# Optimization experiments

Hardware: AMD Instinct MI355X
Metric: run time of the kernel (lower is better)

The kernel has to match this reference:

```python
"""One inference step of a hybrid streaming encoder layer stack (DEPTH layers).

Each layer uses parallel head groups (Hymba-style) with sandwich RMSNorm:
  hn = RMSNorm(x); z = hn @ w_in  (one combined projection, columns split into
  [rglru gate | rglru input | gmlp u | gmlp v]);
  mixer A: causal depthwise conv (width 4) + RG-LRU over 8 block-diagonal heads, * gelu(gate);
  mixer B: gMLP spatial gating over 4 head groups, chunks of 128 positions, chunk-causal
           (64-frame blocks) masked 128x128 position-mixing matrix per head group;
  per-group output RMSNorm, concat, single output projection w_o, post-RMSNorm, residual add;
  channel mixer: up-projection -> causal depthwise conv (width 3) -> GeGLU -> down-projection,
  pre/post RMSNorm, residual add.

Inputs:
  x_prompt       (BATCH, SEQ, D_MODEL)       first SEQ frames of new streams (positions 0..SEQ-1)
  x_sample       (DEC_BATCH, DEC_SEQ, D_MODEL) next frames of running streams (positions PAST_LEN..)
  state_lru_h    (DEPTH, DEC_BATCH, D_A)     RG-LRU hidden state after PAST_LEN frames
  state_lru_conv (DEPTH, DEC_BATCH, 3, D_A)  last 3 pre-conv RG-LRU input rows
  state_ffn_conv (DEPTH, DEC_BATCH, 2, 2*D_FF) last 2 up-projected FFN rows
  weights with a leading DEPTH axis.
Outputs (tuple):
  y_prompt              (BATCH, SEQ, D_MODEL)
  y_sample              (DEC_BATCH, DEC_SEQ, D_MODEL)
  new_lru_h_prompt      (DEPTH, BATCH, D_A)
  new_lru_conv_prompt   (DEPTH, BATCH, 3, D_A)
  new_ffn_conv_prompt   (DEPTH, BATCH, 2, 2*D_FF)
  new_lru_h_sample      (DEPTH, DEC_BATCH, D_A)
  new_lru_conv_sample   (DEPTH, DEC_BATCH, 3, D_A)
  new_ffn_conv_sample   (DEPTH, DEC_BATCH, 2, 2*D_FF)
  new_gmlp_v_sample     (DEPTH, DEC_BATCH, DEC_SEQ, D_B)  normalised v rows of the new 128-chunk
"""
import jax, jax.numpy as jnp
from jax import lax

D_MODEL = 1024
BATCH = 8
SEQ = 2048
DEPTH = 1
DEC_BATCH = 16
DEC_SEQ = 64

CHUNK = 64
D_MIX = D_MODEL
D_A = D_MIX // 2
D_B = D_MIX - D_A
A_HEADS = 8
A_HEAD_DIM = D_A // A_HEADS
B_HEADS = 4
B_HEAD_DIM = D_B // B_HEADS
GMLP_CHUNK = 128
LRU_CONV = 4
LRU_C = 8.0
D_FF = 3 * D_MODEL
FFN_CONV = 3
D_IN = 2 * D_A + 2 * D_B
EPS = 1e-6


def rmsnorm(x, g):
    xf = x.astype(jnp.float32)
    y = xf * lax.rsqrt(jnp.mean(xf * xf, axis=-1, keepdims=True) + EPS) * g.astype(jnp.float32)
    return y.astype(x.dtype)


def layernorm(x, g, b):
    xf = x.astype(jnp.float32)
    mu = jnp.mean(xf, axis=-1, keepdims=True)
    var = jnp.mean(jnp.square(xf - mu), axis=-1, keepdims=True)
    y = (xf - mu) * lax.rsqrt(var + EPS) * g.astype(jnp.float32) + b.astype(jnp.float32)
    return y.astype(x.dtype)


def causal_dwconv(x, prev, w, b):
    """x (B,T,C), prev (B,K-1,C) earlier rows, w (K,C), b (C). Returns y and new last K-1 rows."""
    k = w.shape[0]
    t = x.shape[1]
    xp = jnp.concatenate([prev.astype(x.dtype), x], axis=1)
    y = b
    for j in range(k):
        y = y + xp[:, j:j + t] * w[j]
    return y.astype(x.dtype), xp[:, xp.shape[1] - (k - 1):]


def rg_lru(x, h0, w_r, b_r, w_i, b_i, lam, reset_first):
    """x (B,T,D_A) conv output, h0 (B,D_A). Per-token linear recurrence via associative scan."""
    bsz, t, _ = x.shape
    xf = x.astype(jnp.float32)
    xh = xf.reshape(bsz, t, A_HEADS, A_HEAD_DIM)
    r = jax.nn.sigmoid(jnp.einsum('bthd,hde->bthe', xh, w_r.astype(jnp.float32)).reshape(bsz, t, D_A) + b_r)
    i = jax.nn.sigmoid(jnp.einsum('bthd,hde->bthe', xh, w_i.astype(jnp.float32)).reshape(bsz, t, D_A) + b_i)
    log_a = -LRU_C * r * jax.nn.softplus(-lam.astype(jnp.float32))
    a = jnp.exp(log_a)
    mult = jnp.sqrt(-jnp.expm1(2.0 * log_a))
    if reset_first:
        mult = mult.at[:, 0].set(1.0)
    bterm = mult * (i * xf)
    bterm = bterm.at[:, 0].add(a[:, 0] * h0.astype(jnp.float32))

    def combine(c1, c2):
        a1, b1 = c1
        a2, b2 = c2
        return a1 * a2, a2 * b1 + b2

    _, h = lax.associative_scan(combine, (a, bterm), axis=1)
    return h.astype(x.dtype), h[:, -1].astype(x.dtype)


def spatial_gate(u, vn, w_s, b_s):
    """u, vn (B,T,D_B); T starts at a 128-chunk boundary; T multiple of 128 or T < 128."""
    bsz, t, _ = vn.shape
    l = min(t, GMLP_CHUNK)
    n = t // l
    vh = vn.reshape(bsz, n, l, B_HEADS, B_HEAD_DIM)
    blk = jnp.arange(l) // CHUNK
    mask = blk[:, None] >= blk[None, :]
    w = jnp.where(mask[None], w_s[:, :l, :l], 0.0)
    s = jnp.einsum('hij,bcjhd->bcihd', w, vh) + b_s[:, :l].T[None, None, :, :, None]
    return (u * s.reshape(bsz, t, D_B)).astype(u.dtype)


def layer(x, h0, conv_prev, ffn_prev, reset_first,
          g_pre1, w_in, w_conv_a, b_conv_a, w_r, b_r, w_i, b_i, lam, g_out_a,
          g_v, b_v, w_s, b_s, g_out_b, w_o, g_post1,
          g_pre2, w_up, w_conv_f, b_conv_f, w_down, g_post2):
    hn = rmsnorm(x, g_pre1)
    z = hn @ w_in
    gate_a = z[..., :D_A]
    xa = z[..., D_A:2 * D_A]
    u = z[..., 2 * D_A:2 * D_A + D_B]
    v = z[..., 2 * D_A + D_B:]
    xa_c, new_conv = causal_dwconv(xa, conv_prev, w_conv_a, b_conv_a)
    h, h_last = rg_lru(xa_c, h0, w_r, b_r, w_i, b_i, lam, reset_first)
    ya = rmsnorm(h * jax.nn.gelu(gate_a), g_out_a)
    vn = layernorm(v, g_v, b_v)
    yb = rmsnorm(spatial_gate(u, vn, w_s, b_s), g_out_b)
    mix = jnp.concatenate([ya, yb], axis=-1) @ w_o
    x = x + rmsnorm(mix, g_post1)
    hn2 = rmsnorm(x, g_pre2)
    up = hn2 @ w_up
    upc, new_ffn = causal_dwconv(up, ffn_prev, w_conv_f, b_conv_f)
    f = (jax.nn.gelu(upc[..., :D_FF]) * upc[..., D_FF:]) @ w_down
    x = x + rmsnorm(f, g_post2)
    return x, h_last, new_conv, new_ffn, vn


def setup_inputs(seed: int = 0) -> dict:
    key = jax.random.key(seed)
    ks = iter(jax.random.split(key, 40))
    nrm = lambda shape, s: jax.random.normal(next(ks), shape, jnp.float32) * s
    gain = lambda shape: 1.0 + nrm(shape, 0.05)
    a_base = jax.random.uniform(next(ks), (DEPTH, D_A), jnp.float32, 0.9, 0.999)
    a_root = a_base ** (1.0 / LRU_C)
    lam = jnp.log(a_root) - jnp.log1p(-a_root)
    return {
        "x_prompt": nrm((BATCH, SEQ, D_MODEL), 1.0),
        "x_sample": nrm((DEC_BATCH, DEC_SEQ, D_MODEL), 1.0),
        "state_lru_h": nrm((DEPTH, DEC_BATCH, D_A), 0.5),
        "state_lru_conv": nrm((DEPTH, DEC_BATCH, LRU_CONV - 1, D_A), 1.0),
        "state_ffn_conv": nrm((DEPTH, DEC_BATCH, FFN_CONV - 1, 2 * D_FF), 1.0),
        "g_pre1": gain((DEPTH, D_MODEL)),
        "w_in": nrm((DEPTH, D_MODEL, D_IN), D_MODEL ** -0.5),
        "w_conv_a": nrm((DEPTH, LRU_CONV, D_A), LRU_CONV ** -0.5),
        "b_conv_a": nrm((DEPTH, D_A), 0.02),
        "w_r": nrm((DEPTH, A_HEADS, A_HEAD_DIM, A_HEAD_DIM), A_HEAD_DIM ** -0.5),
        "b_r": nrm((DEPTH, D_A), 0.02),
        "w_i": nrm((DEPTH, A_HEADS, A_HEAD_DIM, A_HEAD_DIM), A_HEAD_DIM ** -0.5),
        "b_i": nrm((DEPTH, D_A), 0.02),
        "lam": lam,
        "g_out_a": gain((DEPTH, D_A)),
        "g_v": gain((DEPTH, D_B)),
        "b_v": nrm((DEPTH, D_B), 0.02),
        "w_s": nrm((DEPTH, B_HEADS, GMLP_CHUNK, GMLP_CHUNK), GMLP_CHUNK ** -0.5),
        "b_s": gain((DEPTH, B_HEADS, GMLP_CHUNK)),
        "g_out_b": gain((DEPTH, D_B)),
        "w_o": nrm((DEPTH, D_MIX, D_MODEL), D_MIX ** -0.5),
        "g_post1": gain((DEPTH, D_MODEL)),
        "g_pre2": gain((DEPTH, D_MODEL)),
        "w_up": nrm((DEPTH, D_MODEL, 2 * D_FF), D_MODEL ** -0.5),
        "w_conv_f": nrm((DEPTH, FFN_CONV, 2 * D_FF), FFN_CONV ** -0.5),
        "b_conv_f": nrm((DEPTH, 2 * D_FF), 0.02),
        "w_down": nrm((DEPTH, D_FF, D_MODEL), D_FF ** -0.5),
        "g_post2": gain((DEPTH, D_MODEL)),
    }


def reference(x_prompt, x_sample, state_lru_h, state_lru_conv, state_ffn_conv,
              g_pre1, w_in, w_conv_a, b_conv_a, w_r, b_r, w_i, b_i, lam, g_out_a,
              g_v, b_v, w_s, b_s, g_out_b, w_o, g_post1,
              g_pre2, w_up, w_conv_f, b_conv_f, w_down, g_post2):
    bp = x_prompt.shape[0]
    xp, xs = x_prompt, x_sample
    hp_l, cp_l, fp_l, hs_l, cs_l, fs_l, vs_l = [], [], [], [], [], [], []
    for l in range(DEPTH):
        w = (g_pre1[l], w_in[l], w_conv_a[l], b_conv_a[l], w_r[l], b_r[l], w_i[l], b_i[l], lam[l],
             g_out_a[l], g_v[l], b_v[l], w_s[l], b_s[l], g_out_b[l], w_o[l], g_post1[l],
             g_pre2[l], w_up[l], w_conv_f[l], b_conv_f[l], w_down[l], g_post2[l])
        h0_p = jnp.zeros((bp, D_A), xp.dtype)
        conv0_p = jnp.zeros((bp, LRU_CONV - 1, D_A), xp.dtype)
        ffn0_p = jnp.zeros((bp, FFN_CONV - 1, 2 * D_FF), xp.dtype)
        xp, hp, cp, fp, _ = layer(xp, h0_p, conv0_p, ffn0_p, True, *w)
        xs, hs, cs, fs, vs = layer(xs, state_lru_h[l], state_lru_conv[l], state_ffn_conv[l], False, *w)
        hp_l.append(hp); cp_l.append(cp); fp_l.append(fp)
        hs_l.append(hs); cs_l.append(cs); fs_l.append(fs); vs_l.append(vs)
    return (xp, xs,
            jnp.stack(hp_l), jnp.stack(cp_l), jnp.stack(fp_l),
            jnp.stack(hs_l), jnp.stack(cs_l), jnp.stack(fs_l), jnp.stack(vs_l))
```

## Files before the change

### kernel.hip

```cpp
#include <hip/hip_runtime.h>
#include <cstdio>
#include <cstdint>
namespace pg8 {
#define PG8_LAS __attribute__((address_space(3)))
typedef unsigned short bf16_t;
typedef short bf16x8 __attribute__((ext_vector_type(8)));
typedef float f32x4 __attribute__((ext_vector_type(4)));
typedef unsigned u32x4 __attribute__((ext_vector_type(4)));
constexpr int BM = 256, BK = 64, HALF = 128, HTB = HALF * BK * 2  , STAGE_BYTES = 8 * HTB, NXCD = 8, WGM = 8;

__host__ __device__ __forceinline__ int lds_byte(int r, int c) { const int st = (r >> 4) * 2 + (c >> 5), rr = r & 15, cc = c & 31, ob = rr * 64 + cc * 2; return st * 1024 + (ob ^ (((ob >> 9) & 1) << 5)); }
__host__ __device__ __forceinline__ void stage_rc(int b, int& R, int& C) { const int st = b / 1024, sb = b % 1024, swz = sb ^ (((sb >> 9) & 1) << 5); R = (st >> 1) * 16 + swz / 64; C = (st & 1) * 32 + (swz % 64) / 2; }
__host__ __device__ __forceinline__ int perm32(int rho) { const int n = rho >> 4, i = rho & 15; return 8 * (i >> 2) + 4 * n + (i & 3); }

struct Unit { int pm, pn; };
struct Gemm { const bf16_t* A; const bf16_t* Bt; int M, N, K; };

struct StaticOrder {
    int nM, nN, nwg, G, c;
    __host__ __device__ void init(int M, int N, int G_, int c_) { nM = M / BM; nN = N / BM; nwg = nM * nN; G = G_; c = c_; }
    __host__ __device__ bool next(int i, Unit& u) const {
        const long L = (long)i * G + c; if (L >= nwg) return false;
        int wgid = (int)L; { const int q = nwg / NXCD, r = nwg % NXCD, xcd = wgid % NXCD, off = wgid / NXCD; wgid = (xcd < r ? xcd * (q + 1) : r * (q + 1) + (xcd - r) * q) + off; }
        const int nig = WGM * nN, gid = wgid / nig, fm = gid * WGM, gsz = (nM - fm) < WGM ? (nM - fm) : WGM;
        u.pm = fm + ((wgid % nig) % gsz); u.pn = (wgid % nig) / gsz; return true;
    }
    __device__ __forceinline__ void a_ready(const Unit&) const {}
    __device__ __forceinline__ void done(const Unit&) const {}
};

__device__ __forceinline__ unsigned cvt_pk_bf16(float lo, float hi) { unsigned r; asm volatile("v_cvt_pk_bf16_f32 %0, %1, %2" : "=v"(r) : "v"(lo), "v"(hi)); return r; }
typedef float f32x2 __attribute__((ext_vector_type(2)));
__device__ __forceinline__ f32x2 gelu_pk(f32x2 v) {
    const f32x2 av = __builtin_elementwise_abs(v), d = av * 0.2316418882f + 1.0f;
    f32x2 t; t.x = __builtin_amdgcn_rcpf(d.x); t.y = __builtin_amdgcn_rcpf(d.y);
    f32x2 q = t * 0.5307027145f + (-0.7265760135f); q = q * t + 0.7107068705f; q = q * t + (-0.142248368f); q = q * t + 0.127414796f; q = q * t;
    const f32x2 s = (v * v) * (-0.72134752044f);
    f32x2 e; e.x = __builtin_amdgcn_exp2f(s.x); e.y = __builtin_amdgcn_exp2f(s.y);
    const f32x2 m = v * (q * e), r = v - m;
    f32x2 o; o.x = v.x < 0.f ? m.x : r.x; o.y = v.y < 0.f ? m.y : r.y; return o;
}

template <int ACT  > struct EpiBf16 {
    static constexpr bool PERM = true, AFTER_DRAIN = false; static_assert(ACT == 0 || ACT == 1, "EpiBf16: ACT is 0 (none) or 1 (gelu_pk)");
    bf16_t* O; int ldc; const float* bias; int split_cols; size_t split_stride; float scale0;
    __device__ __forceinline__ void operator()(const f32x4 (&acc)[2][2][4][2], const Unit& u, int wr, int wc, int fr, int fq) const {
        const int row0 = u.pm * BM + wr * 64 + fr; int colt = u.pn * BM; bf16_t* base = O;
        float sc = 1.f; if (split_cols) { const int t = colt / split_cols; base += (size_t)t * split_stride; colt -= t * split_cols; if (t == 0) sc = scale0; }
        const int col0 = colt + wc * 32 + 8 * fq, bcol0 = u.pn * BM + wc * 32 + 8 * fq;
        f32x4 bv[2][2];
#pragma unroll
        for (int bj = 0; bj < 2; ++bj)
#pragma unroll
            for (int n = 0; n < 2; ++n) bv[bj][n] = bias ? *(const f32x4*)(bias + bcol0 + bj * HALF + 4 * n) : (f32x4){0.f, 0.f, 0.f, 0.f};
#pragma unroll
        for (int ai = 0; ai < 2; ++ai)
#pragma unroll
            for (int m = 0; m < 4; ++m) { bf16_t* rowp = base + (size_t)(row0 + ai * HALF + m * 16) * ldc + col0;
#pragma unroll
                for (int bj = 0; bj < 2; ++bj) { f32x4 v0 = acc[ai][bj][m][0] + bv[bj][0], v1 = acc[ai][bj][m][1] + bv[bj][1];
                    if (ACT == 1) { f32x2 a = gelu_pk((f32x2){v0[0], v0[1]}), b = gelu_pk((f32x2){v0[2], v0[3]}), c = gelu_pk((f32x2){v1[0], v1[1]}), d = gelu_pk((f32x2){v1[2], v1[3]});
                        v0 = (f32x4){a.x, a.y, b.x, b.y}; v1 = (f32x4){c.x, c.y, d.x, d.y}; }
                    v0 = v0 * sc; v1 = v1 * sc; u32x4 w; w.x = cvt_pk_bf16(v0[0], v0[1]); w.y = cvt_pk_bf16(v0[2], v0[3]); w.z = cvt_pk_bf16(v1[0], v1[1]); w.w = cvt_pk_bf16(v1[2], v1[3]);
                    *(u32x4*)(rowp + bj * HALF) = w; } }
    }
};
struct EpiF32 {
    static constexpr bool PERM = false, AFTER_DRAIN = false;
    float* C; int ldc; const float* bias;
    __device__ __forceinline__ void operator()(const f32x4 (&acc)[2][2][4][2], const Unit& u, int wr, int wc, int fr, int fq) const {
        const int row0 = u.pm * BM + wr * 64 + fr, col0 = u.pn * BM + wc * 32 + 4 * fq;
        f32x4 bv[2][2];
#pragma unroll
        for (int bj = 0; bj < 2; ++bj)
#pragma unroll
            for (int n = 0; n < 2; ++n) bv[bj][n] = bias ? *(const f32x4*)(bias + col0 + bj * HALF + n * 16) : (f32x4){0.f, 0.f, 0.f, 0.f};
#pragma unroll
        for (int ai = 0; ai < 2; ++ai)
#pragma unroll
            for (int m = 0; m < 4; ++m) { float* rowp = C + (size_t)(row0 + ai * HALF + m * 16) * ldc + col0;
#pragma unroll
                for (int bj = 0; bj < 2; ++bj)
#pragma unroll
                    for (int n = 0; n < 2; ++n) *(f32x4*)(rowp + bj * HALF + n * 16) = acc[ai][bj][m][n] + bv[bj][n]; }
    }
};
__device__ __forceinline__ float dpp_shr1(float old, float src) { return __builtin_bit_cast(float, __builtin_amdgcn_update_dpp(__builtin_bit_cast(int, old), __builtin_bit_cast(int, src), 0x111, 0xf, 0xf, false)); }
__device__ __forceinline__ float dpp_shr2(float old, float src) { return __builtin_bit_cast(float, __builtin_amdgcn_update_dpp(__builtin_bit_cast(int, old), __builtin_bit_cast(int, src), 0x112, 0xf, 0xf, false)); }
__device__ __forceinline__ float dpp_ror1(float src) { return __builtin_bit_cast(float, __builtin_amdgcn_update_dpp(0, __builtin_bit_cast(int, src), 0x121, 0xf, 0xf, false)); }
__device__ __forceinline__ float dpp_ror2(float src) { return __builtin_bit_cast(float, __builtin_amdgcn_update_dpp(0, __builtin_bit_cast(int, src), 0x122, 0xf, 0xf, false)); }
__device__ __forceinline__ float gelu_tanh(float x) {
    const float t = x * x, inner = x * (2.302208198f + 0.102943240f * t);
    return x * __builtin_amdgcn_rcpf(1.0f + __builtin_amdgcn_exp2f(-inner));
}
__device__ __forceinline__ f32x4 bf4_to_f4(const bf16_t* p) { const unsigned long long w = *(const unsigned long long*)p;
    return (f32x4){__builtin_bit_cast(float, (unsigned)(w << 16)), __builtin_bit_cast(float, (unsigned)w & 0xffff0000u), __builtin_bit_cast(float, (unsigned)(w >> 32) << 16), __builtin_bit_cast(float, (unsigned)(w >> 32) & 0xffff0000u)}; }

struct EpiConvGeglu {
    static constexpr bool PERM = true, AFTER_DRAIN = false;
    bf16_t* HB;
    const bf16_t* UB;
    const float* state;
    const float* wcv;
    const float* bcv;
    float* out_p;
    float* out_s;
    __device__ __forceinline__ void operator()(const f32x4 (&acc)[2][2][4][2], const Unit& u, int wr, int wc, int fr, int fq) const {
        const int cgb = u.pn * 128 + wc * 32 + 8 * fq;
        const int npb = u.pn * 256 + wc * 32 + 8 * fq;
#pragma unroll
        for (int n = 0; n < 2; ++n) {
            const int cg = cgb + 4 * n;
            const f32x4 w0g = *(const f32x4*)(wcv + cg), w1g = *(const f32x4*)(wcv + 6144 + cg), w2g = *(const f32x4*)(wcv + 12288 + cg), bg = *(const f32x4*)(bcv + cg);
            const f32x4 w0v = *(const f32x4*)(wcv + 3072 + cg), w1v = *(const f32x4*)(wcv + 6144 + 3072 + cg), w2v = *(const f32x4*)(wcv + 12288 + 3072 + cg), bv = *(const f32x4*)(bcv + 3072 + cg);
#pragma unroll
            for (int ai = 0; ai < 2; ++ai) {
                const int r0 = u.pm * BM + ai * HALF + wr * 64;
                f32x4 c1g, c2g, c1v, c2v;
                if (r0 >= 16384) { const float* st = state + (size_t)((r0 - 16384) >> 6) * 2 * 6144;
                    c2g = *(const f32x4*)(st + cg); c1g = *(const f32x4*)(st + 6144 + cg); c2v = *(const f32x4*)(st + 3072 + cg); c1v = *(const f32x4*)(st + 6144 + 3072 + cg); }
                else if ((r0 & 2047) == 0) { c1g = c2g = c1v = c2v = (f32x4){0.f, 0.f, 0.f, 0.f}; }
                else { const bf16_t* ub = UB + (size_t)(2 * (r0 >> 6)) * 6144 + npb + 4 * n;
                    c2g = bf4_to_f4(ub); c1g = bf4_to_f4(ub + 6144); c2v = bf4_to_f4(ub + 128); c1v = bf4_to_f4(ub + 6144 + 128); }
#pragma unroll
                for (int m = 0; m < 4; ++m) {
                    const f32x4 xg = acc[ai][0][m][n], xv = acc[ai][1][m][n];
                    f32x4 o1g, o2g, o1v, o2v;
                    if (m == 0) { o1g = c1g; o1v = c1v; o2g = (fr == 0) ? c2g : c1g; o2v = (fr == 0) ? c2v : c1v; }
                    else { const f32x4 pg = acc[ai][0][m > 0 ? m - 1 : 0][n], pv = acc[ai][1][m > 0 ? m - 1 : 0][n];
#pragma unroll
                        for (int e = 0; e < 4; ++e) { o1g[e] = dpp_ror1(pg[e]); o2g[e] = dpp_ror2(pg[e]); o1v[e] = dpp_ror1(pv[e]); o2v[e] = dpp_ror2(pv[e]); } }
                    float res[4];
#pragma unroll
                    for (int e = 0; e < 4; ++e) {
                        const float g1 = dpp_shr1(o1g[e], xg[e]), g2 = dpp_shr2(o2g[e], xg[e]);
                        const float v1 = dpp_shr1(o1v[e], xv[e]), v2 = dpp_shr2(o2v[e], xv[e]);
                        const float cgv = bg[e] + w0g[e] * g2 + w1g[e] * g1 + w2g[e] * xg[e];
                        const float cvv = bv[e] + w0v[e] * v2 + w1v[e] * v1 + w2v[e] * xv[e];
                        res[e] = gelu_tanh(cgv) * cvv;
                    }
                    typedef unsigned u32x2v __attribute__((ext_vector_type(2)));
                    u32x2v w; w.x = cvt_pk_bf16(res[0], res[1]); w.y = cvt_pk_bf16(res[2], res[3]);
                    *(u32x2v*)(HB + (size_t)(r0 + 16 * m + fr) * 3072 + cg) = w;
                }
                const bool smp = r0 >= 16384;
                if ((smp || (((r0 + 64) & 2047) == 0)) && fr >= 14) {
                    float* o = (smp ? out_s + (size_t)((r0 - 16384) >> 6) * 2 * 6144 : out_p + (size_t)(r0 >> 11) * 2 * 6144) + (fr - 14) * 6144;
                    *(f32x4*)(o + cg) = acc[ai][0][3][n]; *(f32x4*)(o + 3072 + cg) = acc[ai][1][3][n];
                }
            }
        }
    }
};
template <class Epi, class Sched, bool ALIGN_EPI = false, bool SP2 = false>
__device__ __forceinline__ void gemm_phase(PG8_LAS unsigned char* lds, const Gemm g, const Sched& S, const Epi& E) {
    const int tid = threadIdx.x, wid = __builtin_amdgcn_readfirstlane(tid >> 6), lane = tid & 63, wr = wid >> 2, wc = wid & 3, fr = lane & 15, fq = lane >> 4;
    const int K = g.K, nt = K / BK;
    unsigned voffA[2], voffB[2];
#pragma unroll
    for (int i = 0; i < 2; ++i) { int R, C; stage_rc(tid * 16 + i * 8192, R, C); const int Rb = Epi::PERM ? ((R & ~31) + perm32(R & 31)) : R;
        voffA[i] = (unsigned)(R * K + C) * 2u; voffB[i] = (unsigned)(Rb * K + C) * 2u; }
    const size_t kstep = (size_t)(BK * 2);
    const size_t hstep = (size_t)HALF * K * 2;
    const size_t tstep = 2 * hstep;
    const unsigned ldsw = (unsigned)wid * 1024u;
    const int aoff = lds_byte(wr * 64 + fr, fq * 8), boff = lds_byte(wc * 32 + fr, fq * 8);
#define PG8_SA(b, h) (((b) * 2 + (h)) * HTB)
#define PG8_SB(b, h) ((4 + (b) * 2 + (h)) * HTB)
#define PG8_STAGE(bufoff, gbase, voff) do { _Pragma("unroll") for (int _i = 0; _i < 2; ++_i) \
        __builtin_amdgcn_global_load_lds((const unsigned*)((const char*)(gbase) + (voff)[_i]), (PG8_LAS unsigned*)(lds + (bufoff) + ldsw + _i * 8192), 16, 0, 0); } while (0)
#define PG8_LDA(dst, b, h) do { _Pragma("unroll") for (int m = 0; m < 4; ++m) _Pragma("unroll") for (int k = 0; k < 2; ++k) dst[m][k] = *(const PG8_LAS bf16x8*)(lds + PG8_SA(b, h) + aoff + m * 2048 + k * 1024); } while (0)
#define PG8_LDB(dst, b, h) do { _Pragma("unroll") for (int n = 0; n < 2; ++n) _Pragma("unroll") for (int k = 0; k < 2; ++k) dst[n][k] = *(const PG8_LAS bf16x8*)(lds + PG8_SB(b, h) + boff + n * 2048 + k * 1024); } while (0)
#define PG8_MMA(ai, bj, At, Bt) do { __builtin_amdgcn_s_setprio(1); _Pragma("unroll") for (int m = 0; m < 4; ++m) _Pragma("unroll") for (int n = 0; n < 2; ++n) _Pragma("unroll") for (int k = 0; k < 2; ++k) \
        acc[ai][bj][m][n] = __builtin_amdgcn_mfma_f32_16x16x32_bf16(Bt[n][k], At[m][k], acc[ai][bj][m][n], 0, 0, 0); __builtin_amdgcn_s_setprio(0); } while (0)
#define PG8_WAIT_V(n) asm volatile("s_waitcnt vmcnt(" #n ")" ::: "memory")
#define PG8_WAIT_L(n) asm volatile("s_waitcnt lgkmcnt(" #n ")" ::: "memory")
#define PG8_BAR __builtin_amdgcn_s_barrier()
#define PG8_SCHED __builtin_amdgcn_sched_barrier(0)
    Unit cur, nxt; int ui = 0;
    if (!S.next(0, cur)) return;
    f32x4 acc[2][2][4][2];
#pragma unroll
    for (int a = 0; a < 2; ++a)
#pragma unroll
        for (int b = 0; b < 2; ++b)
#pragma unroll
            for (int m = 0; m < 4; ++m)
#pragma unroll
                for (int n = 0; n < 2; ++n) acc[a][b][m][n] = (f32x4){0.f, 0.f, 0.f, 0.f};
    bf16x8 At[4][2], B0[2][2], B1[2][2];
    const char* cA = (const char*)g.A + (size_t)cur.pm * tstep; const char* cB = (const char*)g.Bt + (size_t)cur.pn * tstep;
    S.a_ready(cur);
    if constexpr (SP2) {
        PG8_STAGE(PG8_SB(0, 0), cB, voffB); PG8_STAGE(PG8_SB(0, 1), cB + hstep, voffB); PG8_STAGE(PG8_SA(0, 0), cA, voffA); PG8_STAGE(PG8_SA(0, 1), cA + hstep, voffA);
        if (wr == 1) PG8_BAR;
        PG8_WAIT_V(2); PG8_BAR;
        PG8_STAGE(PG8_SB(1, 0), cB + kstep, voffB); PG8_STAGE(PG8_SA(1, 0), cA + kstep, voffA); PG8_STAGE(PG8_SB(1, 1), cB + hstep + kstep, voffB);
        PG8_WAIT_V(6); PG8_BAR;
    } else {
        PG8_STAGE(PG8_SB(0, 0), cB, voffB); PG8_STAGE(PG8_SA(0, 0), cA, voffA); PG8_STAGE(PG8_SB(0, 1), cB + hstep, voffB); PG8_STAGE(PG8_SA(0, 1), cA + hstep, voffA);
        if (wr == 1) PG8_BAR;
        PG8_WAIT_V(4); PG8_BAR;
        PG8_STAGE(PG8_SB(1, 0), cB + kstep, voffB); PG8_STAGE(PG8_SA(1, 0), cA + kstep, voffA); PG8_STAGE(PG8_SB(1, 1), cB + hstep + kstep, voffB);
        PG8_WAIT_V(6); PG8_BAR;
    }
    for (;;) {
        const bool has_next = S.next(ui + 1, nxt);
        const char* nA = has_next ? (const char*)g.A + (size_t)nxt.pm * tstep : cA; const char* nB = has_next ? (const char*)g.Bt + (size_t)nxt.pn * tstep : cB;
        for (int t = 0; t < nt; t += 2) {
            const bool last = (t == nt - 2);
            const char* a1 = cA + (size_t)(t + 1) * kstep;
            const char* a2 = last ? nA : cA + (size_t)(t + 2) * kstep; const char* b2 = last ? nB : cB + (size_t)(t + 2) * kstep;
            const char* a3 = a2 + kstep; const char* b3 = b2 + kstep;
            if (last && has_next) S.a_ready(nxt);
            if constexpr (SP2) {
            PG8_LDB(B0, 0, 0); PG8_LDB(B1, 0, 1); PG8_SCHED; PG8_LDA(At, 0, 0); PG8_STAGE(PG8_SA(1, 1), a1 + hstep, voffA);
            PG8_WAIT_V(8); PG8_WAIT_L(0); PG8_BAR; PG8_MMA(0, 0, At, B0); PG8_MMA(0, 1, At, B1); PG8_BAR; PG8_SCHED;
            PG8_LDA(At, 0, 1); PG8_STAGE(PG8_SB(0, 0), b2, voffB); PG8_STAGE(PG8_SB(0, 1), b2 + hstep, voffB); PG8_STAGE(PG8_SA(0, 0), a2, voffA);
            PG8_WAIT_V(8); PG8_WAIT_L(0); PG8_BAR; PG8_MMA(1, 0, At, B0); PG8_MMA(1, 1, At, B1); PG8_BAR; PG8_SCHED;
            PG8_LDB(B0, 1, 0); PG8_LDB(B1, 1, 1); PG8_SCHED; PG8_LDA(At, 1, 0); PG8_STAGE(PG8_SA(0, 1), a2 + hstep, voffA);
            PG8_WAIT_V(8); PG8_WAIT_L(0); PG8_BAR; PG8_MMA(0, 0, At, B0); PG8_MMA(0, 1, At, B1); PG8_BAR; PG8_SCHED;
            PG8_LDA(At, 1, 1); PG8_STAGE(PG8_SB(1, 0), b3, voffB); PG8_STAGE(PG8_SB(1, 1), b3 + hstep, voffB); PG8_STAGE(PG8_SA(1, 0), a3, voffA);
            PG8_WAIT_V(8); PG8_WAIT_L(0); PG8_BAR; PG8_MMA(1, 0, At, B0); PG8_MMA(1, 1, At, B1); PG8_BAR; PG8_SCHED;
            } else {
            PG8_LDB(B0, 0, 0); PG8_SCHED; PG8_LDA(At, 0, 0); PG8_STAGE(PG8_SA(1, 1), a1 + hstep, voffA);
            PG8_WAIT_L(8); PG8_BAR; PG8_WAIT_L(0); PG8_MMA(0, 0, At, B0); PG8_BAR; PG8_SCHED;
            PG8_LDB(B1, 0, 1); PG8_STAGE(PG8_SB(0, 0), b2, voffB);
            PG8_BAR; PG8_WAIT_L(0); PG8_MMA(0, 1, At, B1); PG8_BAR;
            PG8_LDA(At, 0, 1); PG8_STAGE(PG8_SA(0, 0), a2, voffA);
            PG8_BAR; PG8_WAIT_L(0); PG8_MMA(1, 0, At, B0); PG8_BAR; PG8_SCHED;
            PG8_STAGE(PG8_SB(0, 1), b2 + hstep, voffB);
            PG8_WAIT_V(6); PG8_BAR; PG8_MMA(1, 1, At, B1); PG8_BAR;
            PG8_LDB(B0, 1, 0); PG8_SCHED; PG8_LDA(At, 1, 0); PG8_STAGE(PG8_SA(0, 1), a2 + hstep, voffA);
            PG8_WAIT_L(8); PG8_BAR; PG8_WAIT_L(0); PG8_MMA(0, 0, At, B0); PG8_BAR; PG8_SCHED;
            PG8_LDB(B1, 1, 1); PG8_STAGE(PG8_SB(1, 0), b3, voffB);
            PG8_BAR; PG8_WAIT_L(0); PG8_MMA(0, 1, At, B1); PG8_BAR;
            PG8_LDA(At, 1, 1); PG8_STAGE(PG8_SA(1, 0), a3, voffA);
            PG8_BAR; PG8_WAIT_L(0); PG8_MMA(1, 0, At, B0); PG8_BAR; PG8_SCHED;
            PG8_STAGE(PG8_SB(1, 1), b3 + hstep, voffB);
            PG8_WAIT_V(6); PG8_BAR; PG8_MMA(1, 1, At, B1); PG8_BAR;
            }
// ... 7 lines not shown
            for (int b = 0; b < 2; ++b)
#pragma unroll
                for (int m = 0; m < 4; ++m)
#pragma unroll
                    for (int n = 0; n < 2; ++n) acc[a][b][m][n] = (f32x4){0.f, 0.f, 0.f, 0.f};
        cur = nxt; cA = nA; cB = nB; ++ui;
        if constexpr (ALIGN_EPI) { if (wr == 1) PG8_BAR; }
    }
    PG8_WAIT_V(0);
    if constexpr (!ALIGN_EPI) { if (wr == 0) PG8_BAR; }
    PG8_BAR;
    if constexpr (Epi::AFTER_DRAIN) { E.fused(acc, cur, wr, wc, fr, fq, lds, wid, lane); S.done(cur); }
#undef PG8_SA
#undef PG8_SB
#undef PG8_STAGE
#undef PG8_LDA
#undef PG8_LDB
#undef PG8_MMA
#undef PG8_WAIT_V
#undef PG8_WAIT_L
#undef PG8_BAR
#undef PG8_SCHED
}
}

constexpr int D = 1024, NB = 8, SEQ = 2048, NS = 16, SSEQ = 64, MP = NB * SEQ, M = MP + NS * SSEQ;
constexpr int DA = 512, DB = 512, DIN = 2048, FF = 3072, FF2 = 6144;
constexpr float EPS = 1e-6f;
constexpr size_t O_Y = 0, O_HP = (size_t)M * D, O_CP = O_HP + NB * DA, O_FP = O_CP + NB * 3 * DA, O_HS = O_FP + NB * 2 * FF2, O_CS = O_HS + NS * DA, O_FS = O_CS + NS * 3 * DA, O_VS = O_FS + NS * 2 * FF2,
                 O_END = O_VS + (size_t)NS * SSEQ * DB;
constexpr size_t MiB = 1u << 20;
constexpr size_t WS_CTL = 0, CTL_ZERO_BYTES = 65536;
constexpr size_t WS_WIN = 2 * MiB, WS_WO = 6 * MiB, WS_WUP = 8 * MiB, WS_WDN = 20 * MiB, WS_XN = 26 * MiB, WS_Z = 60 * MiB, WS_MIX = 128 * MiB, WS_HB = 60 * MiB, WS_F = 162 * MiB,
                 WS_XNB = 230 * MiB, WS_UB = 231 * MiB, WS_AGG = 237 * MiB, WS_WRF = 238 * MiB, WS_END = 239 * MiB;
constexpr int LDS_BYTES = 147456;

#define GAS __attribute__((address_space(1)))
#define LAS __attribute__((address_space(3)))
typedef unsigned short bf16;
typedef float f32x4 __attribute__((ext_vector_type(4)));
typedef short bf16x8 __attribute__((ext_vector_type(8)));
typedef unsigned v4u __attribute__((ext_vector_type(4)));
typedef unsigned v2u __attribute__((ext_vector_type(2)));
#define LDS_WAIT() asm volatile("s_waitcnt lgkmcnt(0)" ::: "memory")

__device__ __forceinline__ unsigned f2bf(float f) { unsigned u = __builtin_bit_cast(unsigned, f); return (u + 0x7fffu + ((u >> 16) & 1u)) >> 16; }
__device__ __forceinline__ unsigned pk2(float lo, float hi) { return f2bf(lo) | (f2bf(hi) << 16); }
__device__ __forceinline__ float bf2f(bf16 b) { return __builtin_bit_cast(float, (unsigned)b << 16); }
__device__ __forceinline__ float wave_sum(float v) {
#pragma unroll
    for (int o = 1; o < 64; o <<= 1) v += __shfl_xor(v, o);
    return v;
}
__device__ __forceinline__ float sigmoidf_(float z) { return __builtin_amdgcn_rcpf(1.0f + __builtin_amdgcn_exp2f(-1.4426950408889634f * z)); }

__device__ __forceinline__ void p0_transpose_item(const float* W, int K, int N, bf16* WT, bool up_perm, LAS float* scr, int item, int lane) {
    const int nblk = N / 32, kb = item / nblk, nb = item % nblk, k0 = 64 * kb, n0 = 32 * nb;
#pragma unroll 8
    for (int i = 0; i < 32; ++i) { const int kk = 2 * i + (lane >> 5); scr[kk * 33 + (lane & 31)] = W[(size_t)(k0 + kk) * N + n0 + (lane & 31)]; }
    LDS_WAIT(); asm volatile("" ::: "memory");
    int rb = n0; if (up_perm) { const int hi = n0 >= FF ? 1 : 0, cc = n0 - hi * FF; rb = (cc >> 7) * 256 + hi * 128 + (cc & 127); }
    const int c = lane & 7;
#pragma unroll
    for (int j = 0; j < 4; ++j) { const int n = (lane >> 3) + 8 * j; const LAS float* s = scr + (8 * c) * 33 + n;
        v4u o; o.x = pk2(s[0 * 33], s[1 * 33]); o.y = pk2(s[2 * 33], s[3 * 33]); o.z = pk2(s[4 * 33], s[5 * 33]); o.w = pk2(s[6 * 33], s[7 * 33]);
        *(v4u*)(WT + (size_t)(rb + n) * K + k0 + 8 * c) = o; }
    LDS_WAIT(); asm volatile("" ::: "memory");
}

struct P {
    const float *xp, *xs, *st_h, *st_conv, *st_ffn, *g_pre1, *w_in, *w_conv_a, *b_conv_a, *w_r, *b_r, *w_i, *b_i, *lam, *g_out_a, *g_v, *b_v, *w_s, *b_s, *g_out_b, *w_o, *g_post1, *g_pre2, *w_up,
                *w_conv_f, *b_conv_f, *w_down, *g_post2;
    float* out; unsigned char* ws;
};
__device__ __forceinline__ const float* xrow(const P& p, int m) { return m < MP ? p.xp + (size_t)m * D : p.xs + (size_t)(m - MP) * D; }

__device__ __forceinline__ void row_pre1(const P& p, int m, int lane) {
    const f32x4* xr = (const f32x4*)xrow(p, m) + lane; const f32x4* gr = (const f32x4*)p.g_pre1 + lane;
    f32x4 v[4]; float s = 0.f;
#pragma unroll
    for (int j = 0; j < 4; ++j) { v[j] = xr[64 * j]; s += (v[j].x * v[j].x + v[j].y * v[j].y) + (v[j].z * v[j].z + v[j].w * v[j].w); }
    const float rs = 1.0f / sqrtf(wave_sum(s) * (1.f / D) + EPS);
    unsigned long long* o8 = (unsigned long long*)((bf16*)(p.ws + WS_XN) + (size_t)m * D) + lane;
#pragma unroll
    for (int j = 0; j < 4; ++j) { const f32x4 g = gr[64 * j]; o8[64 * j] = (unsigned long long)pk2(v[j].x * rs * g.x, v[j].y * rs * g.y) | ((unsigned long long)pk2(v[j].z * rs * g.z, v[j].w * rs * g.w) << 32); }
}
__device__ __forceinline__ void row_post1(const P& p, int m, int lane) {
    const f32x4* xr = (const f32x4*)xrow(p, m) + lane; f32x4* yr = (f32x4*)(p.out + O_Y + (size_t)m * D) + lane;
    const f32x4* g1 = (const f32x4*)p.g_post1 + lane; const f32x4* g2 = (const f32x4*)p.g_pre2 + lane;
    f32x4 y[4]; float s = 0.f;
#pragma unroll
    for (int j = 0; j < 4; ++j) { y[j] = yr[64 * j]; s += (y[j].x * y[j].x + y[j].y * y[j].y) + (y[j].z * y[j].z + y[j].w * y[j].w); }
    const float rs = 1.0f / sqrtf(wave_sum(s) * (1.f / D) + EPS); float s2 = 0.f;
#pragma unroll
    for (int j = 0; j < 4; ++j) { y[j] = xr[64 * j] + y[j] * rs * g1[64 * j]; yr[64 * j] = y[j]; s2 += (y[j].x * y[j].x + y[j].y * y[j].y) + (y[j].z * y[j].z + y[j].w * y[j].w); }
    const float rs2 = 1.0f / sqrtf(wave_sum(s2) * (1.f / D) + EPS);
    unsigned long long* o8 = (unsigned long long*)((bf16*)(p.ws + WS_XN) + (size_t)m * D) + lane;
    unsigned long long* b8 = nullptr;
    if (m < MP - 64 && (m & 63) >= 62) b8 = (unsigned long long*)((bf16*)(p.ws + WS_XNB) + (size_t)(2 * ((m >> 6) + 1) + (m & 63) - 62) * D) + lane;
#pragma unroll
    for (int j = 0; j < 4; ++j) { const f32x4 g = g2[64 * j]; const unsigned long long w = (unsigned long long)pk2(y[j].x * rs2 * g.x, y[j].y * rs2 * g.y) | ((unsigned long long)pk2(y[j].z * rs2 * g.z, y[j].w * rs2 * g.w) << 32);
        o8[64 * j] = w; if (b8) b8[64 * j] = w; }
}
__device__ __forceinline__ void row_post2(const P& p, int m, int lane) {
    const f32x4* fr = (const f32x4*)((const float*)(p.ws + WS_F) + (size_t)m * D) + lane; f32x4* yr = (f32x4*)(p.out + O_Y + (size_t)m * D) + lane;
    const f32x4* g1 = (const f32x4*)p.g_post2 + lane;
    f32x4 y[4]; float s = 0.f;
#pragma unroll
    for (int j = 0; j < 4; ++j) { y[j] = fr[64 * j]; s += (y[j].x * y[j].x + y[j].y * y[j].y) + (y[j].z * y[j].z + y[j].w * y[j].w); }
    const float rs = 1.0f / sqrtf(wave_sum(s) * (1.f / D) + EPS);
#pragma unroll
    for (int j = 0; j < 4; ++j) yr[64 * j] = yr[64 * j] + y[j] * rs * g1[64 * j];
}

constexpr int MA_WL = 10752, MA_YS = 8 * MA_WL;
template <bool FINAL>
__device__ __forceinline__ void mixer_a_item(const P& p, LAS unsigned char* lds, int q, int wave, int lane) {
    const bool smp = q >= 256; const int b = q >> 5, cc = q & 31, sidx = q - 256;
    const int row0 = smp ? MP + sidx * SSEQ : b * SEQ + cc * 64;
    const int c = wave * 64 + lane;
    const bf16* Z = (const bf16*)(p.ws + WS_Z);
    float* AGG = (float*)(p.ws + WS_AGG);
    LAS unsigned char* wl = lds + wave * MA_WL;
    LAS bf16* XC = (LAS bf16*)wl;
    LAS float* RB = (LAS float*)(wl + 2560);
    LAS float* IB = (LAS float*)(wl + 2560 + 4096);
    LAS float* YS = (LAS float*)(lds + MA_YS);
    bf16x8 BR[2][4], BI[2][4];
    { const bf16x8* wf = (const bf16x8*)(p.ws + WS_WRF) + (size_t)wave * 8 * 64 + lane;
#pragma unroll
      for (int ks = 0; ks < 2; ++ks)
#pragma unroll
        for (int nt = 0; nt < 4; ++nt) { BR[ks][nt] = wf[(ks * 4 + nt) * 64]; BI[ks][nt] = wf[(size_t)8 * 8 * 64 + (ks * 4 + nt) * 64]; } }
    const float cw0 = p.w_conv_a[c], cw1 = p.w_conv_a[DA + c], cw2 = p.w_conv_a[2 * DA + c], cw3 = p.w_conv_a[3 * DA + c], cb = p.b_conv_a[c];
    const float br = p.b_r[c], bi = p.b_i[c];
    const float m8sp = -8.0f * log1pf(expf(-p.lam[c]));
    float xm3, xm2, xm1, h;
    if (smp) { const float* sc = p.st_conv + (size_t)sidx * 3 * DA; xm3 = sc[c]; xm2 = sc[DA + c]; xm1 = sc[2 * DA + c]; h = FINAL ? p.st_h[(size_t)sidx * DA + c] : 0.f; }
    else if (cc == 0) { xm3 = xm2 = xm1 = 0.f; h = 0.f; }
    else { const bf16* zp = Z + (size_t)(row0 - 3) * DIN + DA + c; xm3 = bf2f(zp[0]); xm2 = bf2f(zp[DIN]); xm1 = bf2f(zp[2 * DIN]); h = 0.f;
        if (FINAL) { const float* ag = AGG + (size_t)(b * 32) * 2 * DA + c; for (int k = 0; k < cc; ++k) h = ag[(size_t)k * 2 * DA] * h + ag[(size_t)k * 2 * DA + DA]; } }
    const bool first = !smp && cc == 0;
// ... 197 lines not shown
    float* Fb = (float*)(ws + WS_F);
    const int lo = args.ph_lo, hi = args.ph_hi;
    volatile LAS unsigned* MISC = (volatile LAS unsigned*)(lds + LDS_BYTES - 64);
    if (tid < 16) MISC[tid] = 0u;
    __syncthreads();
    XcdBarrier bar = xcd_barrier_post((unsigned*)(ws + WS_CTL) + 1024, MISC);
#ifndef PHASE_MASK
#define PHASE_MASK 0x3ff
#endif
#define IN(k) ((((PHASE_MASK) >> (k)) & 1) && lo <= (k) && (k) < hi)
#ifndef SYNC_REPS
#define SYNC_REPS 1
#endif
#ifndef MIX_REPS
#define MIX_REPS 1
#endif
#define SEAM(k) do { if (IN(k) && IN((k) + 1)) { for (int r_ = 0; r_ < SYNC_REPS; ++r_) xcd_barrier(bar); } } while (0)

    if (IN(0)) {
        LAS float* scr = (LAS float*)(lds + wave * 16384);
        constexpr int I_IN = (D / 64) * (DIN / 32), I_O = (D / 64) * (D / 32), I_UP = (D / 64) * (FF2 / 32), I_DN = (FF / 64) * (D / 32);
        for (int it = gw; it < I_IN + I_O + I_UP + I_DN; it += NGW) { int r = it;
            if (r < I_IN) { p0_transpose_item(p.w_in, D, DIN, Wt_in, false, scr, r, lane); continue; } r -= I_IN;
            if (r < I_O) { p0_transpose_item(p.w_o, D, D, Wt_o, false, scr, r, lane); continue; } r -= I_O;
            if (r < I_UP) { p0_transpose_item(p.w_up, D, FF2, Wt_up, true, scr, r, lane); continue; } r -= I_UP;
            p0_transpose_item(p.w_down, FF, D, Wt_dn, false, scr, r, lane); }
        for (int idx = bx * 512 + tid; idx < 2 * 8 * 8 * 64 * 8; idx += G * 512) { const int j = idx & 7, ln = (idx >> 3) & 63, f = (idx >> 9) & 7, hh = (idx >> 12) & 7, mat = idx >> 15;
            const int d = (f >> 2) * 32 + (ln >> 4) * 8 + j, e = (f & 3) * 16 + (ln & 15);
            ((bf16*)(ws + WS_WRF))[idx] = (bf16)f2bf((mat ? p.w_i : p.w_r)[(size_t)hh * 4096 + d * 64 + e]); }
        for (int m = gw; m < M; m += NGW) row_pre1(p, m, lane);
        __syncthreads();
    }
    SEAM(0);
    if (IN(1)) { pg8::Gemm g{XN, Wt_in, M, DIN, D}; pg8::StaticOrder S; S.init(M, DIN, G, bx);
        pg8::EpiBf16<0> E{Zb, DIN, nullptr, 0, 0, 1.f};
        pg8::gemm_phase<pg8::EpiBf16<0>, pg8::StaticOrder, true, true>(lds, g, S, E); }
    SEAM(1);
    for (int rep_ = 0; rep_ < MIX_REPS; ++rep_) {
    if (IN(2)) { for (int it = bx; it < NB * 31; it += G) { const int q = (it / 31) * 32 + it % 31; mixer_a_item<false>(p, lds, q, wave, lane); } }
    SEAM(2);
    if (IN(3)) { for (int it = bx; it < 272 + 144; it += G) { if (it < 272) mixer_a_item<true>(p, lds, it, wave, lane); else mixer_b_item(p, lds, it - 272, wave, lane); } }
    SEAM(3);
    }
    if (IN(4)) { pg8::Gemm g{MIX, Wt_o, M, D, D}; pg8::StaticOrder S; S.init(M, D, G, bx);
        pg8::EpiF32 E{p.out + O_Y, D, nullptr};
        pg8::gemm_phase<pg8::EpiF32, pg8::StaticOrder, true, true>(lds, g, S, E); }
    SEAM(4);
    if (IN(5)) { for (int m = gw; m < M; m += NGW) row_post1(p, m, lane); }
    SEAM(5);
    if (IN(6)) { pg8::Gemm g{XNB, Wt_up, 512, FF2, D}; pg8::StaticOrder S; S.init(512, FF2, G, bx);
        pg8::EpiBf16<0> E{UB, FF2, nullptr, 0, 0, 1.f};
        pg8::gemm_phase<pg8::EpiBf16<0>, pg8::StaticOrder, true, true>(lds, g, S, E); }
    SEAM(6);
    if (IN(7)) { pg8::Gemm g{XN, Wt_up, M, FF2, D}; pg8::StaticOrder S; S.init(M, FF2, G, bx);
        pg8::EpiConvGeglu E{HB, UB, p.st_ffn, p.w_conv_f, p.b_conv_f, p.out + O_FP, p.out + O_FS};
        pg8::gemm_phase<pg8::EpiConvGeglu, pg8::StaticOrder, true, true>(lds, g, S, E); }
    SEAM(7);
    if (IN(8)) { pg8::Gemm g{HB, Wt_dn, M, D, FF}; pg8::StaticOrder S; S.init(M, D, G, bx);
        pg8::EpiF32 E{Fb, D, nullptr};
        pg8::gemm_phase<pg8::EpiF32, pg8::StaticOrder, true, true>(lds, g, S, E); }
    SEAM(8);
    if (IN(9)) { for (int m = gw; m < M; m += NGW) row_post2(p, m, lane); }
#undef IN
#undef SEAM
}

extern "C" void kernel_launch(void* const* d_in, const int* in_sizes, int n_in, void* d_out, int out_size, void* d_ws, size_t ws_size, hipStream_t stream) {
    static int grid = 0;
    if (grid == 0) {
        if (n_in != 28 || (size_t)out_size != O_END || ws_size < WS_END) { fprintf(stderr, "kernel_launch: unexpected shapes: n_in %d out %d ws %zu\n", n_in, out_size, ws_size); grid = -1; return; }
        int dev = 0, cus = 0, per_cu = 0;
        if (hipGetDevice(&dev) != hipSuccess || hipDeviceGetAttribute(&cus, hipDeviceAttributeMultiprocessorCount, dev) != hipSuccess) { grid = -1; return; }
        if (hipFuncSetAttribute((const void*)fwd, hipFuncAttributeMaxDynamicSharedMemorySize, LDS_BYTES) != hipSuccess) { fprintf(stderr, "kernel_launch: hipFuncSetAttribute failed\n"); grid = -1; return; }
        if (hipOccupancyMaxActiveBlocksPerMultiprocessor(&per_cu, (const void*)fwd, 512, LDS_BYTES) != hipSuccess || per_cu < 1) { fprintf(stderr, "kernel_launch: occupancy query failed (%d)\n", per_cu); (void)hipGetLastError(); per_cu = 1; }
        grid = cus * 1;
        if (grid > 256) grid = 256;
    }
    if (grid < 0) return;
    if (hipMemsetAsync((char*)d_ws + WS_CTL, 0, CTL_ZERO_BYTES, stream) != hipSuccess) { fprintf(stderr, "kernel_launch: memset failed\n"); return; }
    Args a{};
    for (int i = 0; i < 28; ++i) a.in[i] = (const float*)d_in[i];
    a.out = (float*)d_out; a.ws = (unsigned char*)d_ws; a.ph_lo = 0; a.ph_hi = NPH;
    void* kargs[] = {&a};
    const hipError_t e = hipLaunchCooperativeKernel((const void*)fwd, dim3(grid), dim3(512), kargs, LDS_BYTES, stream);
    if (e != hipSuccess) fprintf(stderr, "kernel_launch: cooperative launch failed: %s (grid %d)\n", hipGetErrorString(e), grid);
}
```

Baseline: 866.4 us.

## Split-K the decode-row GEMMs to fill idle workgroups in tail waves

```diff
diff --git a/kernel.hip b/kernel.hip
--- a/kernel.hip
+++ b/kernel.hip
@@ -13,8 +13,8 @@
 __host__ __device__ __forceinline__ void stage_rc(int b, int& R, int& C) { const int st = b / 1024, sb = b % 1024, swz = sb ^ (((sb >> 9) & 1) << 5); R = (st >> 1) * 16 + swz / 64; C = (st & 1) * 32 + (swz % 64) / 2; }
 __host__ __device__ __forceinline__ int perm32(int rho) { const int n = rho >> 4, i = rho & 15; return 8 * (i >> 2) + 4 * n + (i & 3); }
 
-struct Unit { int pm, pn; };
-struct Gemm { const bf16_t* A; const bf16_t* Bt; int M, N, K; };
+struct Unit { int pm, pn, k0, ks; };
+struct Gemm { const bf16_t* A; const bf16_t* Bt; int M, N, K, ld; };
 
 struct StaticOrder {
     int nM, nN, nwg, G, c;
@@ -23,12 +23,22 @@
         const long L = (long)i * G + c; if (L >= nwg) return false;
         int wgid = (int)L; { const int q = nwg / NXCD, r = nwg % NXCD, xcd = wgid % NXCD, off = wgid / NXCD; wgid = (xcd < r ? xcd * (q + 1) : r * (q + 1) + (xcd - r) * q) + off; }
         const int nig = WGM * nN, gid = wgid / nig, fm = gid * WGM, gsz = (nM - fm) < WGM ? (nM - fm) : WGM;
-        u.pm = fm + ((wgid % nig) % gsz); u.pn = (wgid % nig) / gsz; return true;
+        u.pm = fm + ((wgid % nig) % gsz); u.pn = (wgid % nig) / gsz; u.k0 = 0; u.ks = 0; return true;
     }
     __device__ __forceinline__ void a_ready(const Unit&) const {}
     __device__ __forceinline__ void done(const Unit&) const {}
 };
 
+struct SplitOrder {
+    int pm0, nP, nN, nS, Kc, c;
+    __host__ __device__ void init(int pm0_, int nP_, int nN_, int nS_, int Kc_, int c_) { pm0 = pm0_; nP = nP_; nN = nN_; nS = nS_; Kc = Kc_; c = c_; }
+    __host__ __device__ bool next(int i, Unit& u) const {
+        if (i > 0 || c >= nP * nN * nS) return false;
+        u.ks = c % nS; u.pn = (c / nS) % nN; u.pm = pm0 + c / (nS * nN); u.k0 = u.ks * Kc; return true;
+    }
+    __device__ __forceinline__ void a_ready(const Unit&) const {}
+    __device__ __forceinline__ void done(const Unit&) const {}
+};
 __device__ __forceinline__ unsigned cvt_pk_bf16(float lo, float hi) { unsigned r; asm volatile("v_cvt_pk_bf16_f32 %0, %1, %2" : "=v"(r) : "v"(lo), "v"(hi)); return r; }
 typedef float f32x2 __attribute__((ext_vector_type(2)));
 __device__ __forceinline__ f32x2 gelu_pk(f32x2 v) {
@@ -67,9 +77,9 @@
 };
 struct EpiF32 {
     static constexpr bool PERM = false, AFTER_DRAIN = false;
-    float* C; int ldc; const float* bias;
+    float* C; int ldc; const float* bias; int pm0; size_t ks_stride;
     __device__ __forceinline__ void operator()(const f32x4 (&acc)[2][2][4][2], const Unit& u, int wr, int wc, int fr, int fq) const {
-        const int row0 = u.pm * BM + wr * 64 + fr, col0 = u.pn * BM + wc * 32 + 4 * fq;
+        const int row0 = (u.pm - pm0) * BM + wr * 64 + fr, col0 = u.pn * BM + wc * 32 + 4 * fq; float* C = this->C + (size_t)u.ks * ks_stride;
         f32x4 bv[2][2];
 #pragma unroll
         for (int bj = 0; bj < 2; ++bj)
@@ -99,7 +109,7 @@
 struct EpiConvGeglu {
     static constexpr bool PERM = true, AFTER_DRAIN = false;
     bf16_t* HB;
-    const bf16_t* UB;
+    const float* UB;
     const float* state;
     const float* wcv;
     const float* bcv;
@@ -120,8 +130,11 @@
                 if (r0 >= 16384) { const float* st = state + (size_t)((r0 - 16384) >> 6) * 2 * 6144;
                     c2g = *(const f32x4*)(st + cg); c1g = *(const f32x4*)(st + 6144 + cg); c2v = *(const f32x4*)(st + 3072 + cg); c1v = *(const f32x4*)(st + 6144 + 3072 + cg); }
                 else if ((r0 & 2047) == 0) { c1g = c2g = c1v = c2v = (f32x4){0.f, 0.f, 0.f, 0.f}; }
-                else { const bf16_t* ub = UB + (size_t)(2 * (r0 >> 6)) * 6144 + npb + 4 * n;
-                    c2g = bf4_to_f4(ub); c1g = bf4_to_f4(ub + 6144); c2v = bf4_to_f4(ub + 128); c1v = bf4_to_f4(ub + 6144 + 128); }
+                else { const float* ub = UB + (size_t)(2 * (r0 >> 6)) * 6144 + npb + 4 * n; constexpr size_t PS = (size_t)512 * 6144;
+#define UB4(off) ((*(const f32x4*)(ub + (off)) + *(const f32x4*)(ub + PS + (off))) + (*(const f32x4*)(ub + 2 * PS + (off)) + *(const f32x4*)(ub + 3 * PS + (off))))
+                    c2g = UB4(0); c1g = UB4(6144); c2v = UB4(128); c1v = UB4(6144 + 128);
+#undef UB4
+                }
 #pragma unroll
                 for (int m = 0; m < 4; ++m) {
                     const f32x4 xg = acc[ai][0][m][n], xv = acc[ai][1][m][n];
@@ -155,7 +168,7 @@
 template <class Epi, class Sched, bool ALIGN_EPI = false, bool SP2 = false>
 __device__ __forceinline__ void gemm_phase(PG8_LAS unsigned char* lds, const Gemm g, const Sched& S, const Epi& E) {
     const int tid = threadIdx.x, wid = __builtin_amdgcn_readfirstlane(tid >> 6), lane = tid & 63, wr = wid >> 2, wc = wid & 3, fr = lane & 15, fq = lane >> 4;
-    const int K = g.K, nt = K / BK;
+    const int K = g.ld, nt = g.K / BK;
     unsigned voffA[2], voffB[2];
 #pragma unroll
     for (int i = 0; i < 2; ++i) { int R, C; stage_rc(tid * 16 + i * 8192, R, C); const int Rb = Epi::PERM ? ((R & ~31) + perm32(R & 31)) : R;
@@ -189,7 +202,7 @@
 #pragma unroll
                 for (int n = 0; n < 2; ++n) acc[a][b][m][n] = (f32x4){0.f, 0.f, 0.f, 0.f};
     bf16x8 At[4][2], B0[2][2], B1[2][2];
-    const char* cA = (const char*)g.A + (size_t)cur.pm * tstep; const char* cB = (const char*)g.Bt + (size_t)cur.pn * tstep;
+    const char* cA = (const char*)g.A + (size_t)cur.pm * tstep + (size_t)cur.k0 * 2; const char* cB = (const char*)g.Bt + (size_t)cur.pn * tstep + (size_t)cur.k0 * 2;
     S.a_ready(cur);
     if constexpr (SP2) {
         PG8_STAGE(PG8_SB(0, 0), cB, voffB); PG8_STAGE(PG8_SB(0, 1), cB + hstep, voffB); PG8_STAGE(PG8_SA(0, 0), cA, voffA); PG8_STAGE(PG8_SA(0, 1), cA + hstep, voffA);
@@ -206,7 +219,7 @@
     }
     for (;;) {
         const bool has_next = S.next(ui + 1, nxt);
-        const char* nA = has_next ? (const char*)g.A + (size_t)nxt.pm * tstep : cA; const char* nB = has_next ? (const char*)g.Bt + (size_t)nxt.pn * tstep : cB;
+        const char* nA = has_next ? (const char*)g.A + (size_t)nxt.pm * tstep + (size_t)nxt.k0 * 2 : cA; const char* nB = has_next ? (const char*)g.Bt + (size_t)nxt.pn * tstep + (size_t)nxt.k0 * 2 : cB;
         for (int t = 0; t < nt; t += 2) {
             const bool last = (t == nt - 2);
             const char* a1 = cA + (size_t)(t + 1) * kstep;
@@ -280,7 +293,9 @@
 constexpr size_t MiB = 1u << 20;
 constexpr size_t WS_CTL = 0, CTL_ZERO_BYTES = 65536;
 constexpr size_t WS_WIN = 2 * MiB, WS_WO = 6 * MiB, WS_WUP = 8 * MiB, WS_WDN = 20 * MiB, WS_XN = 26 * MiB, WS_Z = 60 * MiB, WS_MIX = 128 * MiB, WS_HB = 60 * MiB, WS_F = 162 * MiB,
-                 WS_XNB = 230 * MiB, WS_UB = 231 * MiB, WS_AGG = 237 * MiB, WS_WRF = 238 * MiB, WS_END = 239 * MiB;
+                 WS_XNB = 230 * MiB, WS_UB = 231 * MiB, WS_AGG = 237 * MiB, WS_WRF = 238 * MiB, WS_END = 239 * MiB,
+                 WS_ZP = 162 * MiB  , WS_YP = 162 * MiB  ,
+                 WS_FP = 26 * MiB  , WS_UBP = 162 * MiB  ;
 constexpr int LDS_BYTES = 147456;
 
 #define GAS __attribute__((address_space(1)))
@@ -338,7 +353,10 @@
     const f32x4* g1 = (const f32x4*)p.g_post1 + lane; const f32x4* g2 = (const f32x4*)p.g_pre2 + lane;
     f32x4 y[4]; float s = 0.f;
 #pragma unroll
-    for (int j = 0; j < 4; ++j) { y[j] = yr[64 * j]; s += (y[j].x * y[j].x + y[j].y * y[j].y) + (y[j].z * y[j].z + y[j].w * y[j].w); }
+    for (int j = 0; j < 4; ++j) {
+        if (m < MP) y[j] = yr[64 * j];
+        else { const f32x4* yp = (const f32x4*)((const float*)(p.ws + WS_YP) + (size_t)(m - MP) * D) + lane + 64 * j; y[j] = (yp[0] + yp[262144]) + (yp[2 * 262144] + yp[3 * 262144]); }
+        s += (y[j].x * y[j].x + y[j].y * y[j].y) + (y[j].z * y[j].z + y[j].w * y[j].w); }
     const float rs = 1.0f / sqrtf(wave_sum(s) * (1.f / D) + EPS); float s2 = 0.f;
 #pragma unroll
     for (int j = 0; j < 4; ++j) { y[j] = xr[64 * j] + y[j] * rs * g1[64 * j]; yr[64 * j] = y[j]; s2 += (y[j].x * y[j].x + y[j].y * y[j].y) + (y[j].z * y[j].z + y[j].w * y[j].w); }
@@ -355,7 +373,11 @@
     const f32x4* g1 = (const f32x4*)p.g_post2 + lane;
     f32x4 y[4]; float s = 0.f;
 #pragma unroll
-    for (int j = 0; j < 4; ++j) { y[j] = fr[64 * j]; s += (y[j].x * y[j].x + y[j].y * y[j].y) + (y[j].z * y[j].z + y[j].w * y[j].w); }
+    for (int j = 0; j < 4; ++j) {
+        if (m < MP) y[j] = fr[64 * j];
+        else { const f32x4* fp = (const f32x4*)((const float*)(p.ws + WS_FP) + (size_t)(m - MP) * D) + lane + 64 * j;
+            y[j] = ((fp[0] + fp[262144]) + (fp[2 * 262144] + fp[3 * 262144])) + ((fp[4 * 262144] + fp[5 * 262144]) + (fp[6 * 262144] + fp[7 * 262144])); }
+        s += (y[j].x * y[j].x + y[j].y * y[j].y) + (y[j].z * y[j].z + y[j].w * y[j].w); }
     const float rs = 1.0f / sqrtf(wave_sum(s) * (1.f / D) + EPS);
 #pragma unroll
     for (int j = 0; j < 4; ++j) yr[64 * j] = yr[64 * j] + y[j] * rs * g1[64 * j];
@@ -619,33 +641,48 @@
         __syncthreads();
     }
     SEAM(0);
-    if (IN(1)) { pg8::Gemm g{XN, Wt_in, M, DIN, D}; pg8::StaticOrder S; S.init(M, DIN, G, bx);
+    if (IN(1)) { pg8::Gemm g{XN, Wt_in, MP, DIN, D, D}; pg8::StaticOrder S; S.init(MP, DIN, G, bx);
         pg8::EpiBf16<0> E{Zb, DIN, nullptr, 0, 0, 1.f};
-        pg8::gemm_phase<pg8::EpiBf16<0>, pg8::StaticOrder, true, true>(lds, g, S, E); }
+        pg8::gemm_phase<pg8::EpiBf16<0>, pg8::StaticOrder, true, true>(lds, g, S, E);
+        pg8::Gemm g2{XN, Wt_in, M, DIN, 256, D}; pg8::SplitOrder S2; S2.init(64, 4, 8, 4, 256, bx);
+        pg8::EpiF32 E2{(float*)(ws + WS_ZP), DIN, nullptr, 64, (size_t)1024 * DIN};
+        pg8::gemm_phase<pg8::EpiF32, pg8::SplitOrder, true, true>(lds, g2, S2, E2); }
     SEAM(1);
     for (int rep_ = 0; rep_ < MIX_REPS; ++rep_) {
-    if (IN(2)) { for (int it = bx; it < NB * 31; it += G) { const int q = (it / 31) * 32 + it % 31; mixer_a_item<false>(p, lds, q, wave, lane); } }
+    if (IN(2)) {
+        for (int idx = bx * 512 + tid; idx < 1024 * (DIN / 8); idx += G * 512) {
+            const f32x4* zp = (const f32x4*)(ws + WS_ZP) + (size_t)idx * 2; constexpr size_t SS = (size_t)1024 * DIN / 4;
+            const f32x4 a = (zp[0] + zp[SS]) + (zp[2 * SS] + zp[3 * SS]), b2 = (zp[1] + zp[SS + 1]) + (zp[2 * SS + 1] + zp[3 * SS + 1]);
+            v4u o; o.x = pk2(a.x, a.y); o.y = pk2(a.z, a.w); o.z = pk2(b2.x, b2.y); o.w = pk2(b2.z, b2.w);
+            *((v4u*)(Zb + (size_t)MP * DIN) + idx) = o; }
+        for (int it = bx; it < NB * 31; it += G) { const int q = (it / 31) * 32 + it % 31; mixer_a_item<false>(p, lds, q, wave, lane); } }
     SEAM(2);
     if (IN(3)) { for (int it = bx; it < 272 + 144; it += G) { if (it < 272) mixer_a_item<true>(p, lds, it, wave, lane); else mixer_b_item(p, lds, it - 272, wave, lane); } }
     SEAM(3);
     }
-    if (IN(4)) { pg8::Gemm g{MIX, Wt_o, M, D, D}; pg8::StaticOrder S; S.init(M, D, G, bx);
-        pg8::EpiF32 E{p.out + O_Y, D, nullptr};
-        pg8::gemm_phase<pg8::EpiF32, pg8::StaticOrder, true, true>(lds, g, S, E); }
+    if (IN(4)) { pg8::Gemm g{MIX, Wt_o, MP, D, D, D}; pg8::StaticOrder S; S.init(MP, D, G, bx);
+        pg8::EpiF32 E{p.out + O_Y, D, nullptr, 0, 0};
+        pg8::gemm_phase<pg8::EpiF32, pg8::StaticOrder, true, true>(lds, g, S, E);
+        pg8::Gemm g2{MIX, Wt_o, M, D, 256, D}; pg8::SplitOrder S2; S2.init(64, 4, 4, 4, 256, bx);
+        pg8::EpiF32 E2{(float*)(ws + WS_YP), D, nullptr, 64, (size_t)1024 * D};
+        pg8::gemm_phase<pg8::EpiF32, pg8::SplitOrder, true, true>(lds, g2, S2, E2); }
     SEAM(4);
     if (IN(5)) { for (int m = gw; m < M; m += NGW) row_post1(p, m, lane); }
     SEAM(5);
-    if (IN(6)) { pg8::Gemm g{XNB, Wt_up, 512, FF2, D}; pg8::StaticOrder S; S.init(512, FF2, G, bx);
-        pg8::EpiBf16<0> E{UB, FF2, nullptr, 0, 0, 1.f};
-        pg8::gemm_phase<pg8::EpiBf16<0>, pg8::StaticOrder, true, true>(lds, g, S, E); }
+    if (IN(6)) { pg8::Gemm g{XNB, Wt_up, 512, FF2, 256, D}; pg8::SplitOrder S; S.init(0, 2, 24, 4, 256, bx);
+        pg8::EpiF32 E{(float*)(ws + WS_UBP), FF2, nullptr, 0, (size_t)512 * FF2};
+        pg8::gemm_phase<pg8::EpiF32, pg8::SplitOrder, true, true>(lds, g, S, E); }
     SEAM(6);
-    if (IN(7)) { pg8::Gemm g{XN, Wt_up, M, FF2, D}; pg8::StaticOrder S; S.init(M, FF2, G, bx);
-        pg8::EpiConvGeglu E{HB, UB, p.st_ffn, p.w_conv_f, p.b_conv_f, p.out + O_FP, p.out + O_FS};
+    if (IN(7)) { pg8::Gemm g{XN, Wt_up, M, FF2, D, D}; pg8::StaticOrder S; S.init(M, FF2, G, bx);
+        pg8::EpiConvGeglu E{HB, (const float*)(ws + WS_UBP), p.st_ffn, p.w_conv_f, p.b_conv_f, p.out + O_FP, p.out + O_FS};
         pg8::gemm_phase<pg8::EpiConvGeglu, pg8::StaticOrder, true, true>(lds, g, S, E); }
     SEAM(7);
-    if (IN(8)) { pg8::Gemm g{HB, Wt_dn, M, D, FF}; pg8::StaticOrder S; S.init(M, D, G, bx);
-        pg8::EpiF32 E{Fb, D, nullptr};
-        pg8::gemm_phase<pg8::EpiF32, pg8::StaticOrder, true, true>(lds, g, S, E); }
+    if (IN(8)) { pg8::Gemm g{HB, Wt_dn, MP, D, FF, FF}; pg8::StaticOrder S; S.init(MP, D, G, bx);
+        pg8::EpiF32 E{Fb, D, nullptr, 0, 0};
+        pg8::gemm_phase<pg8::EpiF32, pg8::StaticOrder, true, true>(lds, g, S, E);
+        pg8::Gemm g2{HB, Wt_dn, M, D, 384, FF}; pg8::SplitOrder S2; S2.init(64, 4, 4, 8, 384, bx);
+        pg8::EpiF32 E2{(float*)(ws + WS_FP), D, nullptr, 64, (size_t)1024 * D};
+        pg8::gemm_phase<pg8::EpiF32, pg8::SplitOrder, true, true>(lds, g2, S2, E2); }
     SEAM(8);
     if (IN(9)) { for (int m = gw; m < M; m += NGW) row_post2(p, m, lane); }
 #undef IN
```

Result: no change. 867.3 us (+0.1%).
